# Optimization experiments

Hardware: AMD Instinct MI355X
Metric: run time of the kernel (lower is better)

## Reference

```python
import jax, jax.numpy as jnp
from jax import lax

D_MODEL = 4096
BATCH = 1
SEQ = 16384
DEPTH = 1

MIX_WIDTH = D_MODEL
POOL_WIDTH = D_MODEL // 4
POOL_WINDOWS = (2, 4, 8, 16)
POOL_GROUPS = len(POOL_WINDOWS)
POOL_GROUP_DIM = POOL_WIDTH // POOL_GROUPS
HEAD_DIM = 128
N_HEADS = (MIX_WIDTH - POOL_WIDTH) // HEAD_DIM
N_KV = 4
HPG = N_HEADS // N_KV
KV_WIDTH = N_KV * HEAD_DIM
ROT_DIM = HEAD_DIM // 4
ROPE_THETA = 500000.0
CMP_LEN = 32
CMP_STRIDE = 16
CMP_HIDDEN = 256
SLC_LEN = 64
SLC_TOPK = 16
WIN = 512
Q_BLOCK = 128
D_FF = 11008
CONV_W = 3
PLE_DIM = 256
EPS = 1e-6
NEG = -1e30
BIG = 1e9
OFF_Q = POOL_WIDTH
OFF_KV = OFF_Q + N_HEADS * HEAD_DIM
OFF_G = OFF_KV + 6 * KV_WIDTH
IN_WIDTH = OFF_G + 3 * N_HEADS


def rms_norm(x, w):
    xf = x.astype(jnp.float32)
    y = xf * lax.rsqrt(jnp.mean(xf * xf, axis=-1, keepdims=True) + EPS)
    return (y * w.astype(jnp.float32)).astype(x.dtype)


def rope_partial(x, pos):
    half = ROT_DIM // 2
    inv = ROPE_THETA ** (-jnp.arange(0, ROT_DIM, 2, dtype=jnp.float32) / ROT_DIM)
    ang = pos.astype(jnp.float32)[..., None] * inv
    cos = jnp.cos(ang)[:, :, None, :].astype(x.dtype)
    sin = jnp.sin(ang)[:, :, None, :].astype(x.dtype)
    x1 = x[..., :half]
    x2 = x[..., half:ROT_DIM]
    return jnp.concatenate([x1 * cos - x2 * sin, x2 * cos + x1 * sin, x[..., ROT_DIM:]], axis=-1)


def masked_softmax(s, mask):
    s = jnp.where(mask, s.astype(jnp.float32), NEG)
    return jax.nn.softmax(s, axis=-1) * mask.astype(jnp.float32)


def pool_mixer(u, w_pool, scale):
    B, S, _ = u.shape
    ug = u.reshape(B, S, POOL_GROUPS, POOL_GROUP_DIM).astype(jnp.float32)
    t1 = jnp.arange(1, S + 1, dtype=jnp.float32)
    outs = []
    for gi, w in enumerate(POOL_WINDOWS):
        ch = ug[:, :, gi]
        c = jnp.cumsum(ch, axis=1)
        prev = jnp.pad(c, ((0, 0), (w, 0), (0, 0)))[:, :S]
        cnt = jnp.minimum(t1, float(w))[None, :, None]
        outs.append((c - prev) / cnt - ch)
    m = jnp.stack(outs, axis=2).astype(u.dtype)
    y = jnp.einsum("bsgc,gcd->bsgd", m, w_pool).reshape(B, S, POOL_WIDTH)
    return y * scale


def compress_blocks(kv, pos_emb, w1, w2):
    B, S = kv.shape[:2]
    n_cmp = (S - CMP_LEN) // CMP_STRIDE + 1
    idx = jnp.arange(n_cmp)[:, None] * CMP_STRIDE + jnp.arange(CMP_LEN)[None, :]
    blocks = kv[:, idx] + pos_emb[None, None, :, None, :]
    blocks = blocks.transpose(0, 1, 3, 2, 4).reshape(B, n_cmp, N_KV, CMP_LEN * HEAD_DIM)
    return jax.nn.gelu(blocks @ w1) @ w2


def nsa_attention(q, k_cmp, v_cmp, k_slc, v_slc, k_win, v_win, gates):
    B, S = q.shape[:2]
    n_cmp = k_cmp.shape[1]
    n_slc = S // SLC_LEN
    topk = min(SLC_TOPK, n_slc)
    r = SLC_LEN // CMP_STRIDE
    c = CMP_LEN // CMP_STRIDE
    scale = HEAD_DIM ** -0.5
    cmp_end = jnp.arange(n_cmp) * CMP_STRIDE + CMP_LEN - 1
    kb = k_slc.reshape(B, n_slc, SLC_LEN, N_KV, HEAD_DIM).transpose(0, 3, 1, 2, 4)
    vb = v_slc.reshape(B, n_slc, SLC_LEN, N_KV, HEAD_DIM).transpose(0, 3, 1, 2, 4)
    kw = jnp.pad(k_win, ((0, 0), (WIN, 0), (0, 0), (0, 0)))
    vw = jnp.pad(v_win, ((0, 0), (WIN, 0), (0, 0), (0, 0)))
    bi = jnp.arange(B)[:, None, None, None]
    gi = jnp.arange(N_KV)[None, :, None, None]
    blk_ids = jnp.arange(n_slc)
    pad_imp = r * n_slc + 4 - n_cmp

    def block(qb):
        s0 = qb * Q_BLOCK
        t = s0 + jnp.arange(Q_BLOCK)
        qx = lax.dynamic_slice_in_dim(q, s0, Q_BLOCK, axis=1).reshape(B, Q_BLOCK, N_KV, HPG, HEAD_DIM)
        s_c = jnp.einsum("bqghd,bngd->bghqn", qx, k_cmp) * scale
        p_c = masked_softmax(s_c, cmp_end[None, :] <= t[:, None])
        o_c = jnp.einsum("bghqn,bngd->bqghd", p_c.astype(v_cmp.dtype), v_cmp)
        imp = jnp.pad(p_c.sum(axis=2), ((0, 0), (0, 0), (0, 0), (0, pad_imp)))
        imp_slc = jnp.zeros(imp.shape[:3] + (n_slc,), jnp.float32)
        for m in range(r):
            for n in range(c):
                o = m + n
                imp_slc = imp_slc + imp[..., o:o + r * n_slc:r]
        cur = (t // SLC_LEN)[:, None]
        jj = blk_ids[None, :]
        forced = (jj == 0) | (jj == cur) | (jj == cur - 1)
        sel = jnp.where(jj > cur, NEG, jnp.where(forced, BIG, imp_slc))
        _, idx = lax.top_k(sel, topk)
        ks = kb[bi, gi, idx].reshape(B, N_KV, Q_BLOCK, topk * SLC_LEN, HEAD_DIM)
        vs = vb[bi, gi, idx].reshape(B, N_KV, Q_BLOCK, topk * SLC_LEN, HEAD_DIM)
        kpos = (idx[..., None] * SLC_LEN + jnp.arange(SLC_LEN)).reshape(B, N_KV, 1, Q_BLOCK, topk * SLC_LEN)
        s_s = jnp.einsum("bqghd,bgqkd->bghqk", qx, ks) * scale
        p_s = masked_softmax(s_s, kpos <= t[None, None, None, :, None])
        o_s = jnp.einsum("bghqk,bgqkd->bqghd", p_s.astype(vs.dtype), vs)
        kband = lax.dynamic_slice_in_dim(kw, s0, WIN + Q_BLOCK, axis=1)
        vband = lax.dynamic_slice_in_dim(vw, s0, WIN + Q_BLOCK, axis=1)
        kp = s0 - WIN + jnp.arange(WIN + Q_BLOCK)
        m_w = (kp[None, :] <= t[:, None]) & (kp[None, :] > t[:, None] - WIN) & (kp[None, :] >= 0)
        s_w = jnp.einsum("bqghd,bkgd->bghqk", qx, kband) * scale
        p_w = masked_softmax(s_w, m_w)
        o_w = jnp.einsum("bghqk,bkgd->bqghd", p_w.astype(vband.dtype), vband)
        g = lax.dynamic_slice_in_dim(gates, s0, Q_BLOCK, axis=1)
        shp = (B, Q_BLOCK, N_HEADS, HEAD_DIM)
        out = (g[..., 0:1] * o_c.reshape(shp) + g[..., 1:2] * o_s.reshape(shp)
               + g[..., 2:3] * o_w.reshape(shp))
        return out.reshape(B, Q_BLOCK, N_HEADS * HEAD_DIM)

    out = lax.map(block, jnp.arange(S // Q_BLOCK))
    return out.transpose(1, 0, 2, 3).reshape(B, S, N_HEADS * HEAD_DIM)


def causal_dwconv(a, w, b):
    S = a.shape[1]
    ap = jnp.pad(a, ((0, 0), (CONV_W - 1, 0), (0, 0)))
    y = b
    for k in range(CONV_W):
        y = y + ap[:, k:k + S] * w[k]
    return y


def setup_inputs(seed: int = 0) -> dict:
    key = jax.random.key(seed)
    ks = jax.random.split(key, 32)

    def nrm(k, shape, s):
        return jax.random.normal(k, shape, jnp.float32) * s

    def gain(k, shape):
        return 1.0 + 0.02 * jax.random.normal(k, shape, jnp.float32)

    L = DEPTH
    return {
        "x": nrm(ks[0], (BATCH, SEQ, D_MODEL), 1.0),
        "p": nrm(ks[1], (DEPTH, BATCH, SEQ, PLE_DIM), 1.0),
        "positions": jnp.broadcast_to(jnp.arange(SEQ, dtype=jnp.int32)[None, :], (BATCH, SEQ)),
        "norm1_w": gain(ks[2], (L, D_MODEL)),
        "w_in": nrm(ks[3], (L, D_MODEL, IN_WIDTH), D_MODEL ** -0.5),
        "w_pool": nrm(ks[4], (L, POOL_GROUPS, POOL_GROUP_DIM, POOL_GROUP_DIM), POOL_GROUP_DIM ** -0.5),
        "pool_scale": gain(ks[5], (L, POOL_WIDTH)),
        "q_norm_w": gain(ks[6], (L, HEAD_DIM)),
        "k_norm_cmp_w": gain(ks[7], (L, HEAD_DIM)),
        "k_norm_slc_w": gain(ks[8], (L, HEAD_DIM)),
        "k_norm_win_w": gain(ks[9], (L, HEAD_DIM)),
        "cmp_pos_k": nrm(ks[10], (L, CMP_LEN, HEAD_DIM), 0.02),
        "cmp_pos_v": nrm(ks[11], (L, CMP_LEN, HEAD_DIM), 0.02),
        "cmp_k_w1": nrm(ks[12], (L, CMP_LEN * HEAD_DIM, CMP_HIDDEN), (CMP_LEN * HEAD_DIM) ** -0.5),
        "cmp_k_w2": nrm(ks[13], (L, CMP_HIDDEN, HEAD_DIM), CMP_HIDDEN ** -0.5),
        "cmp_v_w1": nrm(ks[14], (L, CMP_LEN * HEAD_DIM, CMP_HIDDEN), (CMP_LEN * HEAD_DIM) ** -0.5),
        "cmp_v_w2": nrm(ks[15], (L, CMP_HIDDEN, HEAD_DIM), CMP_HIDDEN ** -0.5),
        "w_o": nrm(ks[16], (L, MIX_WIDTH, D_MODEL), MIX_WIDTH ** -0.5),
        "norm2_w": gain(ks[17], (L, D_MODEL)),
        "w_ffn_in": nrm(ks[18], (L, D_MODEL, 2 * D_FF), D_MODEL ** -0.5),
        "conv_w": nrm(ks[19], (L, CONV_W, D_FF), CONV_W ** -0.5),
        "conv_b": nrm(ks[20], (L, D_FF), 0.01),
        "w_ffn_out": nrm(ks[21], (L, D_FF, D_MODEL), D_FF ** -0.5),
        "w_ple_proj": nrm(ks[22], (L, PLE_DIM, D_MODEL), PLE_DIM ** -0.5),
        "ple_norm_w": gain(ks[23], (L, D_MODEL)),
        "ple_gate_norm_w": gain(ks[24], (L, D_MODEL)),
        "w_ple_gate": nrm(ks[25], (L, D_MODEL, D_MODEL), D_MODEL ** -0.5),
    }


def reference(x, p, positions, norm1_w, w_in, w_pool, pool_scale, q_norm_w, k_norm_cmp_w, k_norm_slc_w,
              k_norm_win_w, cmp_pos_k, cmp_pos_v, cmp_k_w1, cmp_k_w2, cmp_v_w1, cmp_v_w2, w_o, norm2_w,
              w_ffn_in, conv_w, conv_b, w_ffn_out, w_ple_proj, ple_norm_w, ple_gate_norm_w, w_ple_gate):
    B, S, _ = x.shape
    n_cmp = (S - CMP_LEN) // CMP_STRIDE + 1
    cmp_end = jnp.arange(n_cmp) * CMP_STRIDE + CMP_LEN - 1
    pos_cmp = positions[:, cmp_end]
    h = x
    for i in range(DEPTH):
        xn = rms_norm(h, norm1_w[i])
        z = xn @ w_in[i]

        def kv(j):
            return z[..., OFF_KV + j * KV_WIDTH:OFF_KV + (j + 1) * KV_WIDTH].reshape(B, S, N_KV, HEAD_DIM)

        u = z[..., :POOL_WIDTH]
        q = z[..., OFF_Q:OFF_KV].reshape(B, S, N_HEADS, HEAD_DIM)
        q = rope_partial(rms_norm(q, q_norm_w[i]), positions)
        kc = compress_blocks(kv(0), cmp_pos_k[i], cmp_k_w1[i], cmp_k_w2[i])
        kc = rope_partial(rms_norm(kc, k_norm_cmp_w[i]), pos_cmp)
        vc = compress_blocks(kv(1), cmp_pos_v[i], cmp_v_w1[i], cmp_v_w2[i])
        k_s = rope_partial(rms_norm(kv(2), k_norm_slc_w[i]), positions)
        v_s = kv(3)
        k_w = rope_partial(rms_norm(kv(4), k_norm_win_w[i]), positions)
        v_w = kv(5)
        gates = jax.nn.sigmoid(z[..., OFF_G:].astype(jnp.float32)).astype(x.dtype).reshape(B, S, N_HEADS, 3)
        o_attn = nsa_attention(q, kc, vc, k_s, v_s, k_w, v_w, gates)
        o_pool = pool_mixer(u, w_pool[i], pool_scale[i])
        h = h + jnp.concatenate([o_pool, o_attn], axis=-1) @ w_o[i]
        hn = rms_norm(h, norm2_w[i])
        ab = hn @ w_ffn_in[i]
        a = causal_dwconv(ab[..., :D_FF], conv_w[i], conv_b[i])
        h = h + (jax.nn.silu(a) * ab[..., D_FF:]) @ w_ffn_out[i]
        e = rms_norm(p[i] @ w_ple_proj[i], ple_norm_w[i])
        g = jax.nn.sigmoid(rms_norm(h, ple_gate_norm_w[i]) @ w_ple_gate[i])
        h = h + e * g
    return h
```

## Files before the change

kernel.hip:

```cpp
#include <hip/hip_runtime.h>
#include <cstdio>
#include <cstdint>

#ifndef PROBE_DBL
#define PROBE_DBL 0
#endif
#define REP(k) _Pragma("unroll") for (int rep_ = 0; rep_ < 1 + ((PROBE_DBL >> (k)) & 1); ++rep_)
#ifndef MK_ONE_LAUNCH
#define MK_ONE_LAUNCH 1
#endif

#define LAS __attribute__((address_space(3)))
typedef unsigned short bf16_t;
typedef short bf16x8 __attribute__((ext_vector_type(8)));
typedef short s16x4 __attribute__((ext_vector_type(4)));
typedef float f32x2 __attribute__((ext_vector_type(2)));
typedef float f32x4 __attribute__((ext_vector_type(4)));
typedef float f32x16 __attribute__((ext_vector_type(16)));
typedef unsigned u32x2 __attribute__((ext_vector_type(2)));
typedef unsigned u32x4 __attribute__((ext_vector_type(4)));

constexpr int S_ = 16384, DM = 4096, INW = 7240, LDZ = 7424, POOLW = 1024, NH = 24, NKV = 4, HPG = 6, HD = 128;
constexpr int OFF_Q = 1024, OFF_KV = 4096, OFF_G = 7168, DFF = 11008, NFI = 22016, PLE = 256, NGATE = 72;
constexpr int ZROWS = S_ + 64, XNROWS = S_ + 256, CHUNK = 8192;
constexpr float EPS = 1e-6f;
constexpr float SM_C = 0.08838834764831845f * 1.4426950408889634f;
constexpr int NWAVES = 8, NTHREADS = 512;

constexpr size_t al256(size_t x) { return (x + 255) / 256 * 256; }
constexpr size_t WS_CTL   = 0;
constexpr size_t CTL_BYTES = 262144;
constexpr size_t WS_SSQ1 = WS_CTL + 65536, WS_SSQ2 = WS_CTL + 131072, WS_SSQ3 = WS_CTL + 196608;
constexpr size_t WS_WIN   = WS_CTL + CTL_BYTES;
constexpr size_t WS_WO    = WS_WIN + al256((size_t)LDZ * DM * 2);
constexpr size_t WS_WFI   = WS_WO + al256((size_t)DM * DM * 2);
constexpr size_t WS_WFO   = WS_WFI + al256((size_t)NFI * DM * 2);
constexpr size_t WS_WG    = WS_WFO + al256((size_t)DM * DFF * 2);
constexpr size_t WS_WPLE  = WS_WG + al256((size_t)DM * DM * 2);
constexpr size_t WS_WPOOL = WS_WPLE + al256((size_t)DM * PLE * 2);
constexpr size_t WS_WC1K  = WS_WPOOL + al256((size_t)1024 * 256 * 2);
constexpr size_t WS_WC1V  = WS_WC1K + al256((size_t)256 * 4096 * 2);
constexpr size_t WS_COS   = WS_WC1V + al256((size_t)256 * 4096 * 2);
constexpr size_t WS_SIN   = WS_COS + al256((size_t)S_ * 16 * 4);
constexpr size_t WS_TAB   = WS_SIN + al256((size_t)S_ * 16 * 4);
constexpr size_t WS_XNP   = WS_TAB + 4096;
constexpr size_t WS_XN    = WS_XNP + (size_t)2 * DM * 2;
constexpr size_t WS_PB    = WS_XN + al256((size_t)XNROWS * DM * 2);
constexpr size_t WS_R     = WS_PB + al256((size_t)S_ * PLE * 2);
constexpr size_t WS_Z     = WS_R;
constexpr size_t WS_M     = WS_Z + al256((size_t)ZROWS * LDZ * 2);
// ... 189 lines not shown
#pragma unroll
                for (int m = 0; m < 4; ++m) { bf16_t* rowp = O + (size_t)(row0 + ai * HALF + m * 16) * ldc + col0;
                    const f32x4 v0 = acc[ai][bj][m][0] * s0, v1 = acc[ai][bj][m][1] * s1;
                    u32x4 w; w.x = cvt_pk_bf16(v0[0], v0[1]); w.y = cvt_pk_bf16(v0[2], v0[3]); w.z = cvt_pk_bf16(v1[0], v1[1]); w.w = cvt_pk_bf16(v1[2], v1[3]);
                    *(u32x4*)(rowp + bj * HALF) = w; } }
    }
};
struct EpiResF32 {
    static constexpr bool PERM = false;
    const float* base; float* C; int ldc; int row_off;
    __device__ __forceinline__ void operator()(const f32x4 (&acc)[2][2][4][2], const Unit& u, int wr, int wc, int fr, int fq) const {
        const int row0 = u.pm * BM + wr * 64 + fr + row_off, col0 = u.pn * BM + wc * 32 + 4 * fq;
#pragma unroll
        for (int ai = 0; ai < 2; ++ai)
#pragma unroll
            for (int m = 0; m < 4; ++m) { const size_t off = (size_t)(row0 + ai * HALF + m * 16) * ldc + col0;
#pragma unroll
                for (int bj = 0; bj < 2; ++bj)
#pragma unroll
                    for (int n = 0; n < 2; ++n) { const f32x4 b = *(const f32x4*)(base + off + bj * HALF + n * 16); *(f32x4*)(C + off + bj * HALF + n * 16) = b + acc[ai][bj][m][n]; }
                asm volatile("" ::: "memory"); }
    }
};
struct EpiResNorm {
    static constexpr bool PERM = false;
    const float* base; float* C; bf16_t* XN; const float* nw; float* ssq; int ldc;
    __device__ __forceinline__ void operator()(const f32x4 (&acc)[2][2][4][2], const Unit& u, int wr, int wc, int fr, int fq) const {
        const int row0 = u.pm * BM + wr * 64 + fr, col0 = u.pn * BM + wc * 32 + 4 * fq;
        f32x4 wv[2][2];
#pragma unroll
        for (int bj = 0; bj < 2; ++bj)
#pragma unroll
            for (int n = 0; n < 2; ++n) wv[bj][n] = *(const f32x4*)(nw + col0 + bj * HALF + n * 16);
        f32x4 bv[2][2][2];
#pragma unroll
        for (int bj = 0; bj < 2; ++bj)
#pragma unroll
            for (int n = 0; n < 2; ++n) bv[0][bj][n] = *(const f32x4*)(base + (size_t)row0 * ldc + col0 + bj * HALF + n * 16);
#pragma unroll
        for (int rg = 0; rg < 8; ++rg) { const int ai = rg >> 2, m = rg & 3; const int row = row0 + ai * HALF + m * 16; const size_t off = (size_t)row * ldc + col0;
            if (rg < 7) { const int ai2 = (rg + 1) >> 2, m2 = (rg + 1) & 3; const size_t off2 = (size_t)(row0 + ai2 * HALF + m2 * 16) * ldc + col0;
#pragma unroll
                for (int bj = 0; bj < 2; ++bj)
#pragma unroll
                    for (int n = 0; n < 2; ++n) bv[(rg + 1) & 1][bj][n] = *(const f32x4*)(base + off2 + bj * HALF + n * 16); }
            float s = 0.f;
#pragma unroll
            for (int bj = 0; bj < 2; ++bj)
#pragma unroll
                for (int n = 0; n < 2; ++n) { const f32x4 v = bv[rg & 1][bj][n] + acc[ai][bj][m][n];
                    *(f32x4*)(C + off + bj * HALF + n * 16) = v; s += v[0] * v[0] + v[1] * v[1] + v[2] * v[2] + v[3] * v[3];
                    u32x2 o; o.x = cvt_pk_bf16(v[0] * wv[bj][n][0], v[1] * wv[bj][n][1]); o.y = cvt_pk_bf16(v[2] * wv[bj][n][2], v[3] * wv[bj][n][3]);
                    *(u32x2*)(XN + off + bj * HALF + n * 16) = o; }
            s += __shfl_xor(s, 16); s += __shfl_xor(s, 32);
            if (fq == 0) unsafeAtomicAdd(ssq + row, s);
        }
    }
};
struct EpiCmpGelu {
    static constexpr bool PERM = false;
    float* H; const float* bias;
    __device__ __forceinline__ void operator()(const f32x4 (&acc)[2][2][4][2], const Unit& u, int wr, int wc, int fr, int fq) const {
        const int row0 = u.pm * BM + wr * 64 + fr, col0 = wc * 32 + 4 * fq; const float* bs = bias + (u.pm >> 4) * 256;
        f32x4 bvv[2][2];
#pragma unroll
        for (int bj = 0; bj < 2; ++bj)
#pragma unroll
            for (int n = 0; n < 2; ++n) bvv[bj][n] = *(const f32x4*)(bs + col0 + bj * HALF + n * 16);
#pragma unroll
        for (int ai = 0; ai < 2; ++ai)
#pragma unroll
            for (int m = 0; m < 4; ++m) { float* rowp = H + (size_t)(row0 + ai * HALF + m * 16) * 256 + col0;
#pragma unroll
                for (int bj = 0; bj < 2; ++bj)
#pragma unroll
                    for (int n = 0; n < 2; ++n) { f32x4 v = acc[ai][bj][m][n] + bvv[bj][n];
#pragma unroll
                        for (int j = 0; j < 4; ++j) { const float xx = v[j], uu = 0.7978845608028654f * (xx + 0.044715f * xx * xx * xx); const float th = 1.0f - 2.0f / (1.0f + __expf(2.0f * uu)); v[j] = 0.5f * xx * (1.0f + th); }
                        *(f32x4*)(rowp + bj * HALF + n * 16) = v; } }
    }
};
struct EpiGate {
    static constexpr bool PERM = false;
    float* C; const bf16_t* eraw; const float* erstd; const float* pw; const float* ssq; int ldc;
    __device__ __forceinline__ void operator()(const f32x4 (&acc)[2][2][4][2], const Unit& u, int wr, int wc, int fr, int fq) const {
        const int row0 = u.pm * BM + wr * 64 + fr, col0 = u.pn * BM + wc * 32 + 4 * fq;
        f32x4 wv[2][2];
#pragma unroll
        for (int bj = 0; bj < 2; ++bj)
#pragma unroll
            for (int n = 0; n < 2; ++n) wv[bj][n] = *(const f32x4*)(pw + col0 + bj * HALF + n * 16);
        f32x4 bv[2][2][2]; u32x2 ev[2][2][2]; float rsv[2], rgv[2];
#pragma unroll
        for (int bj = 0; bj < 2; ++bj)
#pragma unroll
            for (int n = 0; n < 2; ++n) { bv[0][bj][n] = *(const f32x4*)(C + (size_t)row0 * ldc + col0 + bj * HALF + n * 16); ev[0][bj][n] = *(const u32x2*)(eraw + (size_t)row0 * ldc + col0 + bj * HALF + n * 16); }
        rsv[0] = erstd[row0]; rgv[0] = ssq[row0];
#pragma unroll
        for (int rg = 0; rg < 8; ++rg) { const int ai = rg >> 2, m = rg & 3; const int row = row0 + ai * HALF + m * 16; const size_t off = (size_t)row * ldc + col0;
            if (rg < 7) { const int ai2 = (rg + 1) >> 2, m2 = (rg + 1) & 3; const int row2 = row0 + ai2 * HALF + m2 * 16; const size_t off2 = (size_t)row2 * ldc + col0;
#pragma unroll
                for (int bj = 0; bj < 2; ++bj)
#pragma unroll
                    for (int n = 0; n < 2; ++n) { bv[(rg + 1) & 1][bj][n] = *(const f32x4*)(C + off2 + bj * HALF + n * 16); ev[(rg + 1) & 1][bj][n] = *(const u32x2*)(eraw + off2 + bj * HALF + n * 16); }
                rsv[(rg + 1) & 1] = erstd[row2]; rgv[(rg + 1) & 1] = ssq[row2]; }
            const float rs = rsqrtf(rsv[rg & 1] * (1.0f / DM) + EPS), rg_ = rsqrtf(rgv[rg & 1] * (1.0f / DM) + EPS);
#pragma unroll
            for (int bj = 0; bj < 2; ++bj)
#pragma unroll
                for (int n = 0; n < 2; ++n) { const f32x4 b = bv[rg & 1][bj][n]; const u32x2 e = ev[rg & 1][bj][n]; const f32x4 a = acc[ai][bj][m][n]; f32x4 o;
                    o[0] = b[0] + bf_lo(e.x) * rs * wv[bj][n][0] * sigmoidf_(a[0] * rg_); o[1] = b[1] + bf_hi(e.x) * rs * wv[bj][n][1] * sigmoidf_(a[1] * rg_);
                    o[2] = b[2] + bf_lo(e.y) * rs * wv[bj][n][2] * sigmoidf_(a[2] * rg_); o[3] = b[3] + bf_hi(e.y) * rs * wv[bj][n][3] * sigmoidf_(a[3] * rg_);
                    *(f32x4*)(C + off + bj * HALF + n * 16) = o; }
        }
    }
};
struct GFfn {
    const char* A; const char* B; unsigned lda, ldb; int nt;
    __device__ __forceinline__ const char* a_base(const Unit& u) const { return A + ((long)u.pm * 254 - 2) * (long)lda * 2; }
    __device__ __forceinline__ const char* b_base(const Unit& u) const { return B + (size_t)u.pn * 256 * ldb * 2; }
    __device__ __forceinline__ size_t kpairA() const { return 256; }
};
template <int CTRL> __device__ __forceinline__ float dpp_f(float v) { return __int_as_float(__builtin_amdgcn_update_dpp(0, __float_as_int(v), CTRL, 0xf, 0xf, false)); }
struct EpiFfn {
    static constexpr bool PERM = true;
    bf16_t* ACT; const float* cw; const float* cb; LAS float* X; const float* ssq;
    __device__ __forceinline__ void operator()(const f32x4 (&acc)[2][2][4][2], const Unit& u, int wr, int wc, int fr, int fq) const {
        const int colw = wc * 32 + 8 * fq;
        float rsv[2][4];
// ... 23 lines not shown
#pragma unroll
            for (int m = 0; m < 4; ++m) {
                const int r = ai * HALF + wr * 64 + m * 16 + fr; const long t = (long)u.pm * 254 - 2 + r;
                unsigned ow[4];
#pragma unroll
                for (int n = 0; n < 2; ++n) {
                    const f32x4 cur = acc[ai][0][m][n] * rsv[ai][m], up = acc[ai][1][m][n] * rsv[ai][m]; f32x4 o;
#pragma unroll
                    for (int i = 0; i < 4; ++i) {
                        const float c1 = dpp_f<0x121>(cur[i]), p1 = dpp_f<0x121>(pv[n][i]), c2 = dpp_f<0x122>(cur[i]), p2 = dpp_f<0x122>(pv[n][i]);
                        const float x1 = fr >= 1 ? c1 : p1, x2 = fr >= 2 ? c2 : p2;
                        const float y = cbv[n][i] + w0[n][i] * x2 + w1[n][i] * x1 + w2[n][i] * cur[i];
                        o[i] = y * sigmoidf_(y) * up[i];
                    }
                    ow[2 * n] = cvt_pk_bf16(o[0], o[1]); ow[2 * n + 1] = cvt_pk_bf16(o[2], o[3]);
                    pv[n] = cur;
                }
                if (r >= 2 && t < S_) *(u32x4*)(ACT + (size_t)t * DFF + f0) = (u32x4){ow[0], ow[1], ow[2], ow[3]};
            }
        }
    }
};

template <class GD, class Epi>
__device__ __forceinline__ void gemm_phase(LAS unsigned char* lds, const GD g, const StaticOrder& S, const Epi& E) {
    const int tid = threadIdx.x, wid = __builtin_amdgcn_readfirstlane(tid >> 6), lane = tid & 63, wr = wid >> 2, wc = wid & 3, fr = lane & 15, fq = lane >> 4;
    const int nt = g.nt;
    unsigned voffA[2], voffB[2];
#pragma unroll
    for (int i = 0; i < 2; ++i) { int R, C; stage_rc(tid * 16 + i * 8192, R, C); const int Rb = Epi::PERM ? ((R & ~31) + perm32(R & 31)) : R;
        voffA[i] = (unsigned)(R * g.lda + C) * 2u; voffB[i] = (unsigned)(Rb * g.ldb + C) * 2u; }
    const size_t kpA = g.kpairA();
    const size_t hstepA = (size_t)HALF * g.lda * 2, hstepB = (size_t)HALF * g.ldb * 2;
    const unsigned ldsw = (unsigned)wid * 1024u;
    const int aoff = lds_byte(wr * 64 + fr, fq * 8), boff = lds_byte(wc * 32 + fr, fq * 8);
#define PG8_SA(b, h) (((b) * 2 + (h)) * HTB)
#define PG8_SB(b, h) ((4 + (b) * 2 + (h)) * HTB)
#define PG8_STAGE(bufoff, gbase, voff) do { _Pragma("unroll") for (int _i = 0; _i < 2; ++_i) \
        __builtin_amdgcn_global_load_lds((const unsigned*)((const char*)(gbase) + (voff)[_i]), (LAS unsigned*)(lds + (bufoff) + ldsw + _i * 8192), 16, 0, 0); } while (0)
#define PG8_LDA(dst, b, h) do { _Pragma("unroll") for (int m = 0; m < 4; ++m) _Pragma("unroll") for (int k = 0; k < 2; ++k) dst[m][k] = *(const LAS bf16x8*)(lds + PG8_SA(b, h) + aoff + m * 2048 + k * 1024); } while (0)
#define PG8_LDB(dst, b, h) do { _Pragma("unroll") for (int n = 0; n < 2; ++n) _Pragma("unroll") for (int k = 0; k < 2; ++k) dst[n][k] = *(const LAS bf16x8*)(lds + PG8_SB(b, h) + boff + n * 2048 + k * 1024); } while (0)
#define PG8_MMA(ai, bj, At, Bt) do { __builtin_amdgcn_s_setprio(1); _Pragma("unroll") for (int m = 0; m < 4; ++m) _Pragma("unroll") for (int n = 0; n < 2; ++n) _Pragma("unroll") for (int k = 0; k < 2; ++k) \
        acc[ai][bj][m][n] = __builtin_amdgcn_mfma_f32_16x16x32_bf16(Bt[n][k], At[m][k], acc[ai][bj][m][n], 0, 0, 0); __builtin_amdgcn_s_setprio(0); } while (0)
#define PG8_WAIT_V(n) asm volatile("s_waitcnt vmcnt(" #n ")" ::: "memory")
#define PG8_WAIT_L(n) asm volatile("s_waitcnt lgkmcnt(" #n ")" ::: "memory")
#define PG8_BAR __builtin_amdgcn_s_barrier()
#define PG8_SCHED __builtin_amdgcn_sched_barrier(0)
    Unit cur, nxt; int ui = 0;
    if (!S.next(0, cur)) return;
    f32x4 acc[2][2][4][2];
#pragma unroll
    for (int a = 0; a < 2; ++a)
#pragma unroll
        for (int b = 0; b < 2; ++b)
#pragma unroll
            for (int m = 0; m < 4; ++m)
#pragma unroll
                for (int n = 0; n < 2; ++n) acc[a][b][m][n] = (f32x4){0.f, 0.f, 0.f, 0.f};
    bf16x8 At[4][2], B0[2][2], B1[2][2];
    const char* cA = g.a_base(cur); const char* cB = g.b_base(cur);
    PG8_STAGE(PG8_SB(0, 0), cB, voffB); PG8_STAGE(PG8_SA(0, 0), cA, voffA); PG8_STAGE(PG8_SB(0, 1), cB + hstepB, voffB); PG8_STAGE(PG8_SA(0, 1), cA + hstepA, voffA);
    if (wr == 1) PG8_BAR;
    PG8_WAIT_V(4); PG8_BAR;
    PG8_STAGE(PG8_SB(1, 0), cB + 128, voffB); PG8_STAGE(PG8_SA(1, 0), cA + 128, voffA); PG8_STAGE(PG8_SB(1, 1), cB + hstepB + 128, voffB);
    PG8_WAIT_V(6); PG8_BAR;
    for (;;) {
        const bool has_next = S.next(ui + 1, nxt);
        const char* nA = has_next ? g.a_base(nxt) : cA; const char* nB = has_next ? g.b_base(nxt) : cB;
        for (int t = 0; t < nt; t += 2) {
            const bool last = (t == nt - 2);
            const char* a0 = cA + (size_t)(t >> 1) * kpA;
            const char* a1 = a0 + 128;
            const char* a2 = last ? nA : a0 + kpA; const char* b2 = last ? nB : cB + (size_t)(t + 2) * 128;
            const char* a3 = a2 + 128; const char* b3 = b2 + 128;
            PG8_LDB(B0, 0, 0); PG8_SCHED; PG8_LDA(At, 0, 0); PG8_STAGE(PG8_SA(1, 1), a1 + hstepA, voffA);
            PG8_WAIT_L(8); PG8_BAR; PG8_WAIT_L(0); PG8_MMA(0, 0, At, B0); PG8_BAR; PG8_SCHED;
            PG8_LDB(B1, 0, 1); PG8_STAGE(PG8_SB(0, 0), b2, voffB);
            PG8_BAR; PG8_WAIT_L(0); PG8_MMA(0, 1, At, B1); PG8_BAR;
            PG8_LDA(At, 0, 1); PG8_STAGE(PG8_SA(0, 0), a2, voffA);
            PG8_BAR; PG8_WAIT_L(0); PG8_MMA(1, 0, At, B0); PG8_BAR; PG8_SCHED;
            PG8_STAGE(PG8_SB(0, 1), b2 + hstepB, voffB);
            PG8_WAIT_V(6); PG8_BAR; PG8_MMA(1, 1, At, B1); PG8_BAR;
            PG8_LDB(B0, 1, 0); PG8_SCHED; PG8_LDA(At, 1, 0); PG8_STAGE(PG8_SA(0, 1), a2 + hstepA, voffA);
            PG8_WAIT_L(8); PG8_BAR; PG8_WAIT_L(0); PG8_MMA(0, 0, At, B0); PG8_BAR; PG8_SCHED;
            PG8_LDB(B1, 1, 1); PG8_STAGE(PG8_SB(1, 0), b3, voffB);
            PG8_BAR; PG8_WAIT_L(0); PG8_MMA(0, 1, At, B1); PG8_BAR;
            PG8_LDA(At, 1, 1); PG8_STAGE(PG8_SA(1, 0), a3, voffA);
            PG8_BAR; PG8_WAIT_L(0); PG8_MMA(1, 0, At, B0); PG8_BAR; PG8_SCHED;
            PG8_STAGE(PG8_SB(1, 1), b3 + hstepB, voffB);
            PG8_WAIT_V(6); PG8_BAR; PG8_MMA(1, 1, At, B1); PG8_BAR;
        }
        E(acc, cur, wr, wc, fr, fq);
        if (!has_next) break;
#pragma unroll
        for (int a = 0; a < 2; ++a)
#pragma unroll
            for (int b = 0; b < 2; ++b)
#pragma unroll
                for (int m = 0; m < 4; ++m)
#pragma unroll
                    for (int n = 0; n < 2; ++n) acc[a][b][m][n] = (f32x4){0.f, 0.f, 0.f, 0.f};
        cur = nxt; cA = nA; cB = nB; ++ui;
    }
    PG8_WAIT_V(0);
    if (wr == 0) PG8_BAR;
    PG8_BAR;
#undef PG8_SA
#undef PG8_SB
#undef PG8_STAGE
#undef PG8_LDA
#undef PG8_LDB
#undef PG8_MMA
#undef PG8_WAIT_V
#undef PG8_WAIT_L
// ... 310 lines not shown
#pragma unroll
        for (int h = 0; h < 2; ++h) if (ng < N) v[h] = *(const f32x4*)(src + (size_t)(kti * 64 + r + h * 32) * N + ng); }
    for (int idx = bid; idx < total; idx += nb) {
        const int nti = idx % tn, kti = idx / tn;
#pragma unroll
        for (int h = 0; h < 2; ++h) { LAS float* tp = tile + (r + h * 32) * 65 + c4; tp[0] = v[h][0]; tp[1] = v[h][1]; tp[2] = v[h][2]; tp[3] = v[h][3]; }
        {
            const int nx = idx + nb; vn[0] = (f32x4){0.f, 0.f, 0.f, 0.f}; vn[1] = vn[0];
            if (nx < total) { const int nti2 = nx % tn, kti2 = nx / tn, ng2 = nti2 * 64 + c4;
#pragma unroll
                for (int h = 0; h < 2; ++h) if (ng2 < N) vn[h] = *(const f32x4*)(src + (size_t)(kti2 * 64 + r + h * 32) * N + ng2); } }
        __syncthreads();
        const int n = tid >> 3, k8 = (tid & 7) * 8, ngl = nti * 64 + n;
        float e[8];
#pragma unroll
        for (int i = 0; i < 8; ++i) e[i] = tile[(k8 + i) * 65 + n];
        if (ngl < N) { u32x4 w; w.x = cvt_pk_bf16(e[0], e[1]); w.y = cvt_pk_bf16(e[2], e[3]); w.z = cvt_pk_bf16(e[4], e[5]); w.w = cvt_pk_bf16(e[6], e[7]);
            int drow = ngl; if (FFN_REMAP) { const int up = ngl >= DFF ? 1 : 0, f = ngl - up * DFF; drow = (f >> 7) * 256 + up * 128 + (f & 127); }
            *(u32x4*)(dst + (size_t)drow * ldd + kti * 64 + k8) = w; }
        __syncthreads();
        v[0] = vn[0]; v[1] = vn[1];
    }
}
__device__ __forceinline__ void rmsnorm_rows(const float* __restrict__ src, const float* __restrict__ w, bf16_t* __restrict__ dst, int rows, int gw, int nw) {
    const int lane = threadIdx.x & 63;
    f32x4 v[16], vn[16];
    if (gw < rows) { const f32x4* sp = (const f32x4*)(src + (size_t)gw * DM);
#pragma unroll
        for (int i = 0; i < 16; ++i) v[i] = sp[lane + 64 * i]; }
    for (int row = gw; row < rows; row += nw) {
        const int nr = row + nw < rows ? row + nw : row;
        { const f32x4* sp = (const f32x4*)(src + (size_t)nr * DM);
#pragma unroll
          for (int i = 0; i < 16; ++i) vn[i] = sp[lane + 64 * i]; }
        float ss = 0.f;
#pragma unroll
        for (int i = 0; i < 16; ++i) ss += v[i][0] * v[i][0] + v[i][1] * v[i][1] + v[i][2] * v[i][2] + v[i][3] * v[i][3];
        ss = wave_sum(ss);
        const float rstd = rsqrtf(ss * (1.0f / DM) + EPS);
#pragma unroll
        for (int i = 0; i < 16; ++i) { const f32x4 ww = ((const f32x4*)w)[lane + 64 * i];
            u32x2 o; o.x = cvt_pk_bf16(v[i][0] * rstd * ww[0], v[i][1] * rstd * ww[1]); o.y = cvt_pk_bf16(v[i][2] * rstd * ww[2], v[i][3] * rstd * ww[3]);
            *(u32x2*)(dst + (size_t)row * DM + (lane + 64 * i) * 4) = o; }
#pragma unroll
        for (int i = 0; i < 16; ++i) v[i] = vn[i];
    }
}

struct Ptrs {
    bf16_t *Win, *Wo, *Wfi, *Wfo, *Wg, *Wple, *Wpool, *Wc1k, *Wc1v, *XN, *PB, *Z, *M, *KC, *VC, *MIX, *ACT, *ERAW;
    float *COS, *SIN, *TAB, *G, *H1, *L, *OACC, *IMPP, *IMPF, *ERSTD; unsigned* BM;
};

__device__ __forceinline__ void phase_prologue(const Params& P, const Ptrs& W, LAS unsigned char* lds) {
    const int bid = blockIdx.x, nb = gridDim.x, tid = threadIdx.x, lane = tid & 63, wv = tid >> 6;
    const int gw = bid * NWAVES + wv, nw = nb * NWAVES; const size_t gt = (size_t)bid * NTHREADS + tid, ntot = (size_t)nb * NTHREADS;
    LAS float* tile = (LAS float*)lds;
    rmsnorm_rows(P.x, P.norm1_w, W.XN, S_, gw, nw);
    convT(P.w_in, DM, INW, W.Win, DM, tile, bid, nb);
    for (size_t i = gt; i < (size_t)(LDZ - INW) * DM / 8; i += ntot) *(u32x4*)(W.Win + (size_t)INW * DM + i * 8) = (u32x4){0u, 0u, 0u, 0u};
    convT(P.w_o, DM, DM, W.Wo, DM, tile, bid, nb);
    convT<true>(P.w_ffn_in, DM, NFI, W.Wfi, DM, tile, bid, nb);
    for (size_t i = gt; i < (size_t)2 * DM / 8; i += ntot) *(u32x4*)(W.XN - 2 * DM + i * 8) = (u32x4){0u, 0u, 0u, 0u};
    convT(P.w_ffn_out, DFF, DM, W.Wfo, DFF, tile, bid, nb);
    convT(P.w_ple_gate, DM, DM, W.Wg, DM, tile, bid, nb);
    convT(P.w_ple_proj, PLE, DM, W.Wple, PLE, tile, bid, nb);
    for (int g = 0; g < 4; ++g) convT(P.w_pool + (size_t)g * 65536, 256, 256, W.Wpool + (size_t)g * 65536, 256, tile, bid, nb);
    convT(P.cmp_k_w1, 4096, 256, W.Wc1k, 4096, tile, bid, nb);
    convT(P.cmp_v_w1, 4096, 256, W.Wc1v, 4096, tile, bid, nb);
    for (size_t i = gt; i < (size_t)S_ * PLE / 8; i += ntot) { const f32x4 a = *(const f32x4*)(P.p + i * 8), b = *(const f32x4*)(P.p + i * 8 + 4);
        u32x4 w; w.x = cvt_pk_bf16(a[0], a[1]); w.y = cvt_pk_bf16(a[2], a[3]); w.z = cvt_pk_bf16(b[0], b[1]); w.w = cvt_pk_bf16(b[2], b[3]); *(u32x4*)(W.PB + i * 8) = w; }
    for (size_t i = gt; i < (size_t)S_ * 16; i += ntot) { const int t = (int)(i >> 4), fi = (int)(i & 15);
        const float inv = exp2f(-(float)fi * (18.931568569324174f / 16.0f)); const float ang = (float)P.positions[t] * inv;
        const double ad = (double)ang; const double kk = rint(ad * 0.15915494309189535); const float rf = (float)(ad - kk * 6.283185307179586);
        W.COS[i] = __cosf(rf); W.SIN[i] = __sinf(rf); }
    for (int o = gw; o < 512; o += nw) { const int which = o >> 8, j = o & 255; const float* pe = which ? P.cmp_pos_v : P.cmp_pos_k; const float* w1 = which ? P.cmp_v_w1 : P.cmp_k_w1;
        float s = 0.f; for (int r = lane; r < 4096; r += 64) s += pe[r] * w1[(size_t)r * 256 + j];
        s = wave_sum(s); if (lane == 0) W.TAB[o] = s; }
    if (gw == 0) { float mq = fmaxf(fabsf(P.q_norm_w[lane]), fabsf(P.q_norm_w[lane + 64])); mq = wave_max(mq);
        float mc = wave_max(fmaxf(fabsf(P.k_norm_cmp_w[lane]), fabsf(P.k_norm_cmp_w[lane + 64])));
        float ms = wave_max(fmaxf(fabsf(P.k_norm_slc_w[lane]), fabsf(P.k_norm_slc_w[lane + 64])));
        float mw = wave_max(fmaxf(fabsf(P.k_norm_win_w[lane]), fabsf(P.k_norm_win_w[lane + 64])));
        const float c = 11.313708498984761f * 1.4426950408889634f * mq * 1.01f;
        if (lane == 0) { W.TAB[512] = c * mc; W.TAB[513] = c * ms; W.TAB[514] = c * mw; } }
}

__device__ __forceinline__ void phase_postz(const Params& P, const Ptrs& W, int gw, int nw) {
    const int tid = threadIdx.x, lane = tid & 63;
// ... 192 lines not shown
        for (int base = 0, rnd = 0; base < 1640 + G; base += G, ++rnd) {
            int ut, g;
            if (G == 256) { const int x = bid & 7, r = bid >> 3, k = rnd * 32 + ((rnd & 1) ? 31 - r : r); if (k >= 205) break; g = x & 3; ut = 409 - (2 * k + (x >> 2)); }
            else { const int Lu = base + ((rnd & 1) ? G - 1 - bid : bid); if (Lu >= 1640) continue; ut = 409 - Lu / 4; g = Lu % 4; }
            att::attn_unit<att::MODE_SLC>(AA, (LAS char*)lds, ut, g, 0); }
        SEAM(6);
    }
    if (IN(7)) {
        PHASE_VARS
        { pg8::GStd g{(const char*)W.MIX, (const char*)W.Wo, DM, DM, DM / 64}; pg8::StaticOrder S; S.init(S_ / 256, DM / 256, G, bid);
          pg8::EpiResNorm E{P.x, P.out, W.XN, P.norm2_w, (float*)(P.ws + WS_SSQ1), DM}; pg8::gemm_phase(lds, g, S, E); }
        { pg8::GStd g{(const char*)W.PB, (const char*)W.Wple, PLE, PLE, PLE / 64}; pg8::StaticOrder S; S.init(S_ / 256, DM / 256, G, bid);
          pg8::EpiBf16Ssq E{W.ERAW, DM, (float*)(P.ws + WS_SSQ3)}; pg8::gemm_phase(lds, g, S, E); }
        SEAM(7);
    }
    if (IN(8)) {
        PHASE_VARS
        pg8::GFfn g{(const char*)W.XN, (const char*)W.Wfi, DM, DM, DM / 64}; pg8::StaticOrder S; S.init(65, DFF / 128, G, bid);
        pg8::EpiFfn E{W.ACT, P.conv_w, P.conv_b, (LAS float*)(lds + LDS_XCH), (const float*)(P.ws + WS_SSQ1)}; REP(8) { pg8::gemm_phase(lds, g, S, E); } SEAM(8);
    }
    if (IN(9)) {
        PHASE_VARS
        pg8::GStd g{(const char*)W.ACT, (const char*)W.Wfo, DFF, DFF, DFF / 64}; pg8::StaticOrder S; S.init(S_ / 256, DM / 256, G, bid);
        pg8::EpiResNorm E{P.out, P.out, W.XN, P.ple_gate_norm_w, (float*)(P.ws + WS_SSQ2), DM}; pg8::gemm_phase(lds, g, S, E); SEAM(9);
    }
    if (IN(10)) {
        PHASE_VARS
        pg8::GStd g{(const char*)W.XN, (const char*)W.Wg, DM, DM, DM / 64}; pg8::StaticOrder S; S.init(S_ / 256, DM / 256, G, bid);
        pg8::EpiGate E{P.out, W.ERAW, (const float*)(P.ws + WS_SSQ3), P.ple_norm_w, (const float*)(P.ws + WS_SSQ2), DM}; pg8::gemm_phase(lds, g, S, E);
    }
#undef IN
#undef SEAM
}

extern "C" void kernel_launch(void* const* d_in, const int* in_sizes, int n_in, void* d_out, int out_size, void* d_ws, size_t ws_size, hipStream_t stream) {
    static int grid = 0;
    if (grid == 0) {
        if (n_in != 27 || in_sizes[0] != S_ * DM || out_size != S_ * DM || ws_size < WS_NEED) {
            fprintf(stderr, "kernel_launch: unexpected shapes (n_in %d, in0 %d, out %d, ws %zu < %zu); nothing launched\n", n_in, n_in > 0 ? in_sizes[0] : -1, out_size, ws_size, (size_t)WS_NEED); grid = -1; return; }
        int dev = 0, cus = 0, per_cu = 0;
        if (hipGetDevice(&dev) != hipSuccess || hipDeviceGetAttribute(&cus, hipDeviceAttributeMultiprocessorCount, dev) != hipSuccess) { grid = -1; return; }
        if (hipFuncSetAttribute((const void*)fwd, hipFuncAttributeMaxDynamicSharedMemorySize, LDS_BYTES) != hipSuccess) { fprintf(stderr, "kernel_launch: hipFuncSetAttribute failed\n"); grid = -1; return; }
        if (hipOccupancyMaxActiveBlocksPerMultiprocessor(&per_cu, (const void*)fwd, NTHREADS, LDS_BYTES) != hipSuccess || per_cu < 1) { fprintf(stderr, "kernel_launch: occupancy query says %d\n", per_cu); (void)hipGetLastError(); }
        grid = cus > 256 ? 256 : cus;
    }
    if (grid < 0) return;
    (void)hipMemsetAsync((char*)d_ws + WS_CTL, 0, CTL_BYTES, stream);
    Params P{};
    const float** fp = (const float**)&P;
    P.x = (const float*)d_in[0]; P.p = (const float*)d_in[1]; P.positions = (const int*)d_in[2]; P.norm1_w = (const float*)d_in[3]; P.w_in = (const float*)d_in[4];
    P.w_pool = (const float*)d_in[5]; P.pool_scale = (const float*)d_in[6]; P.q_norm_w = (const float*)d_in[7]; P.k_norm_cmp_w = (const float*)d_in[8];
    P.k_norm_slc_w = (const float*)d_in[9]; P.k_norm_win_w = (const float*)d_in[10]; P.cmp_pos_k = (const float*)d_in[11]; P.cmp_pos_v = (const float*)d_in[12];
// ... 15 lines not shown
```

Baseline: 7.906 ms.

## Run PLE gate GEMM in FP8 with scaled MFMA and FP8 normalized activations

The final PLE gate GEMM now runs on FP8 operands. The FFN-out epilogue writes the normalized activations as FP8 instead of bf16, and the gate weights are transposed into FP8 with a fixed scale of 128. The GEMM uses the 16x16x128 f8f6f4 scaled MFMA with unit block scales and treats the K stride as halved bytes. This halves operand bytes and doubles MFMA throughput for that phase, at the cost of reduced precision in the sigmoid gate input and a hand-inserted nop hazard delay.

```diff
diff --git a/kernel.hip b/kernel.hip
--- a/kernel.hip
+++ b/kernel.hip
@@ -19,6 +19,8 @@
 typedef float f32x16 __attribute__((ext_vector_type(16)));
 typedef unsigned u32x2 __attribute__((ext_vector_type(2)));
 typedef unsigned u32x4 __attribute__((ext_vector_type(4)));
+typedef int i32x4 __attribute__((ext_vector_type(4)));
+typedef int i32x8 __attribute__((ext_vector_type(8)));
 
 constexpr int S_ = 16384, DM = 4096, INW = 7240, LDZ = 7424, POOLW = 1024, NH = 24, NKV = 4, HPG = 6, HD = 128;
 constexpr int OFF_Q = 1024, OFF_KV = 4096, OFF_G = 7168, DFF = 11008, NFI = 22016, PLE = 256, NGATE = 72;
@@ -26,6 +28,7 @@
 constexpr float EPS = 1e-6f;
 constexpr float SM_C = 0.08838834764831845f * 1.4426950408889634f;
 constexpr int NWAVES = 8, NTHREADS = 512;
+constexpr float WG8_SCALE = 128.0f;
 
 constexpr size_t al256(size_t x) { return (x + 255) / 256 * 256; }
 constexpr size_t WS_CTL   = 0;
@@ -261,7 +264,8 @@
                 asm volatile("" ::: "memory"); }
     }
 };
-struct EpiResNorm {
+template <bool FP8OUT>
+struct EpiResNormT {
     static constexpr bool PERM = false;
     const float* base; float* C; bf16_t* XN; const float* nw; float* ssq; int ldc;
     __device__ __forceinline__ void operator()(const f32x4 (&acc)[2][2][4][2], const Unit& u, int wr, int wc, int fr, int fq) const {
@@ -289,13 +293,17 @@
 #pragma unroll
                 for (int n = 0; n < 2; ++n) { const f32x4 v = bv[rg & 1][bj][n] + acc[ai][bj][m][n];
                     *(f32x4*)(C + off + bj * HALF + n * 16) = v; s += v[0] * v[0] + v[1] * v[1] + v[2] * v[2] + v[3] * v[3];
-                    u32x2 o; o.x = cvt_pk_bf16(v[0] * wv[bj][n][0], v[1] * wv[bj][n][1]); o.y = cvt_pk_bf16(v[2] * wv[bj][n][2], v[3] * wv[bj][n][3]);
-                    *(u32x2*)(XN + off + bj * HALF + n * 16) = o; }
+                    if (FP8OUT) { int pk = __builtin_amdgcn_cvt_pk_fp8_f32(v[0] * wv[bj][n][0], v[1] * wv[bj][n][1], 0, false); pk = __builtin_amdgcn_cvt_pk_fp8_f32(v[2] * wv[bj][n][2], v[3] * wv[bj][n][3], pk, true);
+                        *(int*)((unsigned char*)XN + off + bj * HALF + n * 16) = pk; }
+                    else { u32x2 o; o.x = cvt_pk_bf16(v[0] * wv[bj][n][0], v[1] * wv[bj][n][1]); o.y = cvt_pk_bf16(v[2] * wv[bj][n][2], v[3] * wv[bj][n][3]);
+                        *(u32x2*)(XN + off + bj * HALF + n * 16) = o; } }
             s += __shfl_xor(s, 16); s += __shfl_xor(s, 32);
             if (fq == 0) unsafeAtomicAdd(ssq + row, s);
         }
     }
 };
+typedef EpiResNormT<false> EpiResNorm;
+typedef EpiResNormT<true> EpiResNormF8;
 struct EpiCmpGelu {
     static constexpr bool PERM = false;
     float* H; const float* bias;
@@ -321,7 +329,7 @@
 };
 struct EpiGate {
     static constexpr bool PERM = false;
-    float* C; const bf16_t* eraw; const float* erstd; const float* pw; const float* ssq; int ldc;
+    float* C; const bf16_t* eraw; const float* erstd; const float* pw; const float* ssq; int ldc; float ascale;
     __device__ __forceinline__ void operator()(const f32x4 (&acc)[2][2][4][2], const Unit& u, int wr, int wc, int fr, int fq) const {
         const int row0 = u.pm * BM + wr * 64 + fr, col0 = u.pn * BM + wc * 32 + 4 * fq;
         f32x4 wv[2][2];
@@ -343,7 +351,7 @@
 #pragma unroll
                     for (int n = 0; n < 2; ++n) { bv[(rg + 1) & 1][bj][n] = *(const f32x4*)(C + off2 + bj * HALF + n * 16); ev[(rg + 1) & 1][bj][n] = *(const u32x2*)(eraw + off2 + bj * HALF + n * 16); }
                 rsv[(rg + 1) & 1] = erstd[row2]; rgv[(rg + 1) & 1] = ssq[row2]; }
-            const float rs = rsqrtf(rsv[rg & 1] * (1.0f / DM) + EPS), rg_ = rsqrtf(rgv[rg & 1] * (1.0f / DM) + EPS);
+            const float rs = rsqrtf(rsv[rg & 1] * (1.0f / DM) + EPS), rg_ = rsqrtf(rgv[rg & 1] * (1.0f / DM) + EPS) * ascale;
 #pragma unroll
             for (int bj = 0; bj < 2; ++bj)
 #pragma unroll
@@ -413,7 +421,7 @@
     }
 };
 
-template <class GD, class Epi>
+template <class GD, class Epi, bool F8 = false>
 __device__ __forceinline__ void gemm_phase(LAS unsigned char* lds, const GD g, const StaticOrder& S, const Epi& E) {
     const int tid = threadIdx.x, wid = __builtin_amdgcn_readfirstlane(tid >> 6), lane = tid & 63, wr = wid >> 2, wc = wid & 3, fr = lane & 15, fq = lane >> 4;
     const int nt = g.nt;
@@ -429,10 +437,18 @@
 #define PG8_SB(b, h) ((4 + (b) * 2 + (h)) * HTB)
 #define PG8_STAGE(bufoff, gbase, voff) do { _Pragma("unroll") for (int _i = 0; _i < 2; ++_i) \
         __builtin_amdgcn_global_load_lds((const unsigned*)((const char*)(gbase) + (voff)[_i]), (LAS unsigned*)(lds + (bufoff) + ldsw + _i * 8192), 16, 0, 0); } while (0)
-#define PG8_LDA(dst, b, h) do { _Pragma("unroll") for (int m = 0; m < 4; ++m) _Pragma("unroll") for (int k = 0; k < 2; ++k) dst[m][k] = *(const LAS bf16x8*)(lds + PG8_SA(b, h) + aoff + m * 2048 + k * 1024); } while (0)
-#define PG8_LDB(dst, b, h) do { _Pragma("unroll") for (int n = 0; n < 2; ++n) _Pragma("unroll") for (int k = 0; k < 2; ++k) dst[n][k] = *(const LAS bf16x8*)(lds + PG8_SB(b, h) + boff + n * 2048 + k * 1024); } while (0)
-#define PG8_MMA(ai, bj, At, Bt) do { __builtin_amdgcn_s_setprio(1); _Pragma("unroll") for (int m = 0; m < 4; ++m) _Pragma("unroll") for (int n = 0; n < 2; ++n) _Pragma("unroll") for (int k = 0; k < 2; ++k) \
-        acc[ai][bj][m][n] = __builtin_amdgcn_mfma_f32_16x16x32_bf16(Bt[n][k], At[m][k], acc[ai][bj][m][n], 0, 0, 0); __builtin_amdgcn_s_setprio(0); } while (0)
+#define PG8_LDA(dst, b, h) do { if constexpr (F8) { _Pragma("unroll") for (int m = 0; m < 4; ++m) { const i32x4 lo_ = *(const LAS i32x4*)(lds + PG8_SA(b, h) + aoff + m * 2048), hi_ = *(const LAS i32x4*)(lds + PG8_SA(b, h) + aoff + m * 2048 + 1024); \
+            dst##8[m] = __builtin_shufflevector(lo_, hi_, 0, 1, 2, 3, 4, 5, 6, 7); } } \
+        else { _Pragma("unroll") for (int m = 0; m < 4; ++m) _Pragma("unroll") for (int k = 0; k < 2; ++k) dst[m][k] = *(const LAS bf16x8*)(lds + PG8_SA(b, h) + aoff + m * 2048 + k * 1024); } } while (0)
+#define PG8_LDB(dst, b, h) do { if constexpr (F8) { _Pragma("unroll") for (int n = 0; n < 2; ++n) { const i32x4 lo_ = *(const LAS i32x4*)(lds + PG8_SB(b, h) + boff + n * 2048), hi_ = *(const LAS i32x4*)(lds + PG8_SB(b, h) + boff + n * 2048 + 1024); \
+            dst##8[n] = __builtin_shufflevector(lo_, hi_, 0, 1, 2, 3, 4, 5, 6, 7); } } \
+        else { _Pragma("unroll") for (int n = 0; n < 2; ++n) _Pragma("unroll") for (int k = 0; k < 2; ++k) dst[n][k] = *(const LAS bf16x8*)(lds + PG8_SB(b, h) + boff + n * 2048 + k * 1024); } } while (0)
+#define PG8_MMA(ai, bj, At, Bt) do { __builtin_amdgcn_s_setprio(1); \
+        if constexpr (F8) { _Pragma("unroll") for (int m = 0; m < 4; ++m) _Pragma("unroll") for (int n = 0; n < 2; ++n) \
+            asm volatile("v_mfma_scale_f32_16x16x128_f8f6f4 %0, %1, %2, %0, %3, %3 op_sel_hi:[0,0,0]" : "+v"(acc[ai][bj][m][n]) : "v"(Bt##8[n]), "v"(At##8[m]), "v"(one_scale)); } \
+        else { _Pragma("unroll") for (int m = 0; m < 4; ++m) _Pragma("unroll") for (int n = 0; n < 2; ++n) _Pragma("unroll") for (int k = 0; k < 2; ++k) \
+            acc[ai][bj][m][n] = __builtin_amdgcn_mfma_f32_16x16x32_bf16(Bt[n][k], At[m][k], acc[ai][bj][m][n], 0, 0, 0); } \
+        __builtin_amdgcn_s_setprio(0); } while (0)
 #define PG8_WAIT_V(n) asm volatile("s_waitcnt vmcnt(" #n ")" ::: "memory")
 #define PG8_WAIT_L(n) asm volatile("s_waitcnt lgkmcnt(" #n ")" ::: "memory")
 #define PG8_BAR __builtin_amdgcn_s_barrier()
@@ -449,6 +465,9 @@
 #pragma unroll
                 for (int n = 0; n < 2; ++n) acc[a][b][m][n] = (f32x4){0.f, 0.f, 0.f, 0.f};
     bf16x8 At[4][2], B0[2][2], B1[2][2];
+    i32x8 At8[4], B08[2], B18[2];
+    (void)At; (void)B0; (void)B1; (void)At8; (void)B08; (void)B18;
+    int one_scale = 0x7F7F7F7F; (void)one_scale;
     const char* cA = g.a_base(cur); const char* cB = g.b_base(cur);
     PG8_STAGE(PG8_SB(0, 0), cB, voffB); PG8_STAGE(PG8_SA(0, 0), cA, voffA); PG8_STAGE(PG8_SB(0, 1), cB + hstepB, voffB); PG8_STAGE(PG8_SA(0, 1), cA + hstepA, voffA);
     if (wr == 1) PG8_BAR;
@@ -481,6 +500,7 @@
             PG8_STAGE(PG8_SB(1, 1), b3 + hstepB, voffB);
             PG8_WAIT_V(6); PG8_BAR; PG8_MMA(1, 1, At, B1); PG8_BAR;
         }
+        if constexpr (F8) asm volatile("s_nop 15\n\ts_nop 15\n\ts_nop 15" ::: "memory");
         E(acc, cur, wr, wc, fr, fq);
         if (!has_next) break;
 #pragma unroll
@@ -837,6 +857,33 @@
         v[0] = vn[0]; v[1] = vn[1];
     }
 }
+__device__ __forceinline__ void convT8(const float* __restrict__ src, int K, int N, unsigned char* __restrict__ dst, int ldd, float scale, LAS float* tile, int bid, int nb) {
+    const int tid = threadIdx.x, tk = K >> 6, tn = (N + 63) >> 6, total = tk * tn;
+    const int r = tid >> 4, c4 = (tid & 15) * 4;
+    f32x4 v[2] = {{0.f, 0.f, 0.f, 0.f}, {0.f, 0.f, 0.f, 0.f}}, vn[2];
+    if (bid < total) { const int nti = bid % tn, kti = bid / tn, ng = nti * 64 + c4;
+#pragma unroll
+        for (int h = 0; h < 2; ++h) if (ng < N) v[h] = *(const f32x4*)(src + (size_t)(kti * 64 + r + h * 32) * N + ng); }
+    for (int idx = bid; idx < total; idx += nb) {
+        const int nti = idx % tn, kti = idx / tn;
+#pragma unroll
+        for (int h = 0; h < 2; ++h) { LAS float* tp = tile + (r + h * 32) * 65 + c4; tp[0] = v[h][0]; tp[1] = v[h][1]; tp[2] = v[h][2]; tp[3] = v[h][3]; }
+        { const int nx = idx + nb; vn[0] = (f32x4){0.f, 0.f, 0.f, 0.f}; vn[1] = vn[0];
+            if (nx < total) { const int nti2 = nx % tn, kti2 = nx / tn, ng2 = nti2 * 64 + c4;
+#pragma unroll
+                for (int h = 0; h < 2; ++h) if (ng2 < N) vn[h] = *(const f32x4*)(src + (size_t)(kti2 * 64 + r + h * 32) * N + ng2); } }
+        __syncthreads();
+        const int n = tid >> 3, k8 = (tid & 7) * 8, ngl = nti * 64 + n;
+        float e[8];
+#pragma unroll
+        for (int i = 0; i < 8; ++i) e[i] = tile[(k8 + i) * 65 + n] * scale;
+        if (ngl < N) { int p0 = __builtin_amdgcn_cvt_pk_fp8_f32(e[0], e[1], 0, false); p0 = __builtin_amdgcn_cvt_pk_fp8_f32(e[2], e[3], p0, true);
+            int p1 = __builtin_amdgcn_cvt_pk_fp8_f32(e[4], e[5], 0, false); p1 = __builtin_amdgcn_cvt_pk_fp8_f32(e[6], e[7], p1, true);
+            *(u32x2*)(dst + (size_t)ngl * ldd + kti * 64 + k8) = (u32x2){(unsigned)p0, (unsigned)p1}; }
+        __syncthreads();
+        v[0] = vn[0]; v[1] = vn[1];
+    }
+}
 __device__ __forceinline__ void rmsnorm_rows(const float* __restrict__ src, const float* __restrict__ w, bf16_t* __restrict__ dst, int rows, int gw, int nw) {
     const int lane = threadIdx.x & 63;
     f32x4 v[16], vn[16];
@@ -878,7 +925,7 @@
     convT<true>(P.w_ffn_in, DM, NFI, W.Wfi, DM, tile, bid, nb);
     for (size_t i = gt; i < (size_t)2 * DM / 8; i += ntot) *(u32x4*)(W.XN - 2 * DM + i * 8) = (u32x4){0u, 0u, 0u, 0u};
     convT(P.w_ffn_out, DFF, DM, W.Wfo, DFF, tile, bid, nb);
-    convT(P.w_ple_gate, DM, DM, W.Wg, DM, tile, bid, nb);
+    convT8(P.w_ple_gate, DM, DM, (unsigned char*)W.Wg, DM, WG8_SCALE, tile, bid, nb);
     convT(P.w_ple_proj, PLE, DM, W.Wple, PLE, tile, bid, nb);
     for (int g = 0; g < 4; ++g) convT(P.w_pool + (size_t)g * 65536, 256, 256, W.Wpool + (size_t)g * 65536, 256, tile, bid, nb);
     convT(P.cmp_k_w1, 4096, 256, W.Wc1k, 4096, tile, bid, nb);
@@ -1117,12 +1164,13 @@
     if (IN(9)) {
         PHASE_VARS
         pg8::GStd g{(const char*)W.ACT, (const char*)W.Wfo, DFF, DFF, DFF / 64}; pg8::StaticOrder S; S.init(S_ / 256, DM / 256, G, bid);
-        pg8::EpiResNorm E{P.out, P.out, W.XN, P.ple_gate_norm_w, (float*)(P.ws + WS_SSQ2), DM}; pg8::gemm_phase(lds, g, S, E); SEAM(9);
+        pg8::EpiResNormF8 E{P.out, P.out, W.XN, P.ple_gate_norm_w, (float*)(P.ws + WS_SSQ2), DM}; pg8::gemm_phase(lds, g, S, E); SEAM(9);
     }
     if (IN(10)) {
         PHASE_VARS
-        pg8::GStd g{(const char*)W.XN, (const char*)W.Wg, DM, DM, DM / 64}; pg8::StaticOrder S; S.init(S_ / 256, DM / 256, G, bid);
-        pg8::EpiGate E{P.out, W.ERAW, (const float*)(P.ws + WS_SSQ3), P.ple_norm_w, (const float*)(P.ws + WS_SSQ2), DM}; pg8::gemm_phase(lds, g, S, E);
+        pg8::GStd g{(const char*)W.XN, (const char*)W.Wg, DM / 2, DM / 2, DM / 128}; pg8::StaticOrder S; S.init(S_ / 256, DM / 256, G, bid);
+        pg8::EpiGate E{P.out, W.ERAW, (const float*)(P.ws + WS_SSQ3), P.ple_norm_w, (const float*)(P.ws + WS_SSQ2), DM, 1.0f / WG8_SCALE};
+        pg8::gemm_phase<pg8::GStd, pg8::EpiGate, true>(lds, g, S, E);
     }
 #undef IN
 #undef SEAM
```

Result: faster. 7.741 ms (-2.1%).
